# Optimization experiments

Hardware: AMD Instinct MI355X
Metric: run time of the kernel (lower is better)

## Reference

```python
"""Bidirectional hybrid encoder trunk: DEPTH interleaved residual layers.

Layer i uses token mixer (i mod 2): 0 -> grouped Fourier mixing (FNet style,
real part of the 2-D DFT over (positions, group channels), then a linear map),
1 -> windowed grouped-query attention (+-128 tokens, rotary, per-head sink
logit, banded 128-token blocks). Every layer is followed by a PEER product-key
expert-retrieval channel mixer. Pre-RMSNorm before every sub-layer, plain
residual adds, one final RMSNorm.

Input  x: (BATCH, SEQ, D_MODEL) float32
Output  : (BATCH, SEQ, D_MODEL)
"""
import jax, jax.numpy as jnp
from jax import lax

D_MODEL = 2048
BATCH = 4
SEQ = 4096
DEPTH = 2

N_MIXERS = 2
N_FOURIER_LAYERS = (DEPTH + 1) // 2
N_ATTN_LAYERS = DEPTH // 2
FOURIER_GROUPS = 8
FOURIER_GROUP_WIDTH = D_MODEL // FOURIER_GROUPS
HEAD_DIM = 64
N_Q_HEADS = D_MODEL // HEAD_DIM
N_KV_HEADS = N_Q_HEADS // 4
Q_PER_KV = N_Q_HEADS // N_KV_HEADS
QKV_WIDTH = (N_Q_HEADS + 2 * N_KV_HEADS) * HEAD_DIM
WINDOW = 128
BLOCK = 128
ROPE_THETA = 10000.0
PEER_HEADS = 8
N_KEYS = 128
N_EXPERTS = N_KEYS * N_KEYS
PEER_QUERY_DIM = 256
PEER_HALF = PEER_QUERY_DIM // 2
PEER_TOPK = 16
PEER_CHUNK = 128
EPS = 1e-6
NEG_INF = -1e30


def rmsnorm(x, g):
    xf = x.astype(jnp.float32)
    y = xf * lax.rsqrt(jnp.mean(xf * xf, axis=-1, keepdims=True) + EPS)
    return (y * g.astype(jnp.float32)).astype(x.dtype)


def fourier_mixer(h, w_o):
    B, S, D = h.shape
    hg = h.astype(jnp.float32).reshape(B, S, FOURIER_GROUPS, FOURIER_GROUP_WIDTH)
    hg = jnp.transpose(hg, (0, 2, 1, 3))
    y = jnp.fft.fft2(hg, axes=(-2, -1), norm='ortho').real
    y = jnp.transpose(y, (0, 2, 1, 3)).reshape(B, S, D).astype(h.dtype)
    return y @ w_o


def rope(x, pos):
    hd = x.shape[-1]
    inv_freq = ROPE_THETA ** (-jnp.arange(0, hd, 2, dtype=jnp.float32) / hd)
    ang = pos[:, None] * inv_freq[None, :]
    cos = jnp.cos(ang)[None, :, None, :]
    sin = jnp.sin(ang)[None, :, None, :]
    xf = x.astype(jnp.float32)
    x1, x2 = xf[..., : hd // 2], xf[..., hd // 2:]
    out = jnp.concatenate([x1 * cos - x2 * sin, x2 * cos + x1 * sin], axis=-1)
    return out.astype(x.dtype)


def _band_windows(t, nb):
    B, S, KV, hd = t.shape
    tp = jnp.pad(t, ((0, 0), (BLOCK, BLOCK), (0, 0), (0, 0))).reshape(B, nb + 2, BLOCK, KV, hd)
    return jnp.concatenate([tp[:, :-2], tp[:, 1:-1], tp[:, 2:]], axis=2)


def windowed_gqa_mixer(h, w_qkv, w_o, sinks):
    B, S, D = h.shape
    nb = S // BLOCK
    qkv = h @ w_qkv
    q = qkv[..., : N_Q_HEADS * HEAD_DIM].reshape(B, S, N_Q_HEADS, HEAD_DIM)
    k = qkv[..., N_Q_HEADS * HEAD_DIM:(N_Q_HEADS + N_KV_HEADS) * HEAD_DIM].reshape(B, S, N_KV_HEADS, HEAD_DIM)
    v = qkv[..., (N_Q_HEADS + N_KV_HEADS) * HEAD_DIM:].reshape(B, S, N_KV_HEADS, HEAD_DIM)
    pos = jnp.arange(S, dtype=jnp.float32)
    q = rope(q, pos)
    k = rope(k, pos)
    qb = q.reshape(B, nb, BLOCK, N_KV_HEADS, Q_PER_KV, HEAD_DIM)
    kw = _band_windows(k, nb)
    vw = _band_windows(v, nb)
    scale = HEAD_DIM ** -0.5
    scores = jnp.einsum('bnqkgd,bnskd->bnkgqs', qb, kw).astype(jnp.float32) * scale
    qi = jnp.arange(BLOCK)[:, None]
    si = jnp.arange(3 * BLOCK)[None, :]
    band = jnp.abs(si - BLOCK - qi) <= WINDOW
    key_pos = jnp.arange(nb)[:, None] * BLOCK - BLOCK + jnp.arange(3 * BLOCK)[None, :]
    inside = (key_pos >= 0) & (key_pos < S)
    mask = band[None, :, :] & inside[:, None, :]
    scores = jnp.where(mask[None, :, None, None, :, :], scores, NEG_INF)
    sink = sinks.astype(jnp.float32).reshape(N_KV_HEADS, Q_PER_KV)[None, None, :, :, None, None]
    m = jnp.maximum(jnp.max(scores, axis=-1, keepdims=True), sink)
    p = jnp.exp(scores - m)
    p = p / (jnp.sum(p, axis=-1, keepdims=True) + jnp.exp(sink - m))
    out = jnp.einsum('bnkgqs,bnskd->bnqkgd', p.astype(vw.dtype), vw).reshape(B, S, D)
    return out @ w_o


def peer_mixer(h, w_q, sub_keys, u, v):
    B, S, D = h.shape
    T = B * S

    def chunk_fn(xc):
        C = xc.shape[0]
        q = (xc @ w_q).reshape(C, PEER_HEADS, 2, PEER_HALF)
        s = jnp.einsum('chpd,hpkd->chpk', q, sub_keys).astype(jnp.float32)
        s1, i1 = lax.top_k(s[:, :, 0], PEER_TOPK)
        s2, i2 = lax.top_k(s[:, :, 1], PEER_TOPK)
        cand = (s1[..., :, None] + s2[..., None, :]).reshape(C, PEER_HEADS, PEER_TOPK * PEER_TOPK)
        cidx = (i1[..., :, None] * N_KEYS + i2[..., None, :]).reshape(C, PEER_HEADS, PEER_TOPK * PEER_TOPK)
        top, sel = lax.top_k(cand, PEER_TOPK)
        eidx = jnp.take_along_axis(cidx, sel, axis=-1)
        g = jax.nn.softmax(top, axis=-1)
        u_sel = jnp.take(u, eidx, axis=0)
        a = jax.nn.gelu(jnp.einsum('chkd,cd->chk', u_sel, xc).astype(jnp.float32))
        v_sel = jnp.take(v, eidx, axis=0)
        return jnp.einsum('chk,chkd->cd', (g * a).astype(xc.dtype), v_sel)

    out = lax.map(chunk_fn, h.reshape(T // PEER_CHUNK, PEER_CHUNK, D))
    return out.reshape(B, S, D)


def setup_inputs(seed: int = 0) -> dict:
    key = jax.random.key(seed)
    ks = jax.random.split(key, 13)
    f32 = jnp.float32
    sd = D_MODEL ** -0.5
    x = jax.random.normal(ks[0], (BATCH, SEQ, D_MODEL), f32)
    mix_norm = 1.0 + 0.02 * jax.random.normal(ks[1], (DEPTH, D_MODEL), f32)
    ffn_norm = 1.0 + 0.02 * jax.random.normal(ks[2], (DEPTH, D_MODEL), f32)
    fourier_w_o = jax.random.normal(ks[3], (N_FOURIER_LAYERS, D_MODEL, D_MODEL), f32) * sd
    attn_w_qkv = jax.random.normal(ks[4], (N_ATTN_LAYERS, D_MODEL, QKV_WIDTH), f32) * sd
    attn_w_o = jax.random.normal(ks[5], (N_ATTN_LAYERS, D_MODEL, D_MODEL), f32) * sd
    attn_sinks = 0.5 * jax.random.normal(ks[6], (N_ATTN_LAYERS, N_Q_HEADS), f32)
    peer_w_q = jax.random.normal(ks[7], (DEPTH, D_MODEL, PEER_HEADS * PEER_QUERY_DIM), f32) * sd
    peer_sub_keys = jax.random.normal(ks[8], (DEPTH, PEER_HEADS, 2, N_KEYS, PEER_HALF), f32) * PEER_HALF ** -0.5
    peer_u = jax.random.normal(ks[9], (DEPTH, N_EXPERTS, D_MODEL), f32) * sd
    peer_v = jax.random.normal(ks[10], (DEPTH, N_EXPERTS, D_MODEL), f32) * (PEER_HEADS * PEER_TOPK) ** -0.5
    final_norm = 1.0 + 0.02 * jax.random.normal(ks[11], (D_MODEL,), f32)
    return {"x": x, "mix_norm": mix_norm, "ffn_norm": ffn_norm, "fourier_w_o": fourier_w_o,
            "attn_w_qkv": attn_w_qkv, "attn_w_o": attn_w_o, "attn_sinks": attn_sinks,
            "peer_w_q": peer_w_q, "peer_sub_keys": peer_sub_keys, "peer_u": peer_u,
            "peer_v": peer_v, "final_norm": final_norm}


def reference(x, mix_norm, ffn_norm, fourier_w_o, attn_w_qkv, attn_w_o, attn_sinks,
              peer_w_q, peer_sub_keys, peer_u, peer_v, final_norm):
    for i in range(DEPTH):
        h = rmsnorm(x, mix_norm[i])
        j = i // N_MIXERS
        if i % N_MIXERS == 0:
            x = x + fourier_mixer(h, fourier_w_o[j])
        else:
            x = x + windowed_gqa_mixer(h, attn_w_qkv[j], attn_w_o[j], attn_sinks[j])
        h = rmsnorm(x, ffn_norm[i])
        x = x + peer_mixer(h, peer_w_q[i], peer_sub_keys[i], peer_u[i], peer_v[i])
    return rmsnorm(x, final_norm)
```

## Files before the change

### kernel.hip

```cpp
#include <hip/hip_runtime.h>
#include <hip/hip_cooperative_groups.h>
namespace cg = cooperative_groups;
#include <cstdio>
#include <cstdint>
#include <cmath>

constexpr int DM = 2048, NB = 4, SEQ = 4096, T = NB * SEQ;
constexpr int FG = 8, FW = 256;
constexpr int HD = 64, NQH = 32, NKVH = 8, QKVW = 3072;
constexpr int PH = 8, NKEYS = 128, NEXP = 16384, PTOPK = 16;
constexpr float EPS = 1e-6f;
namespace pg8 {
#define PG8_LAS __attribute__((address_space(3)))
typedef unsigned short bf16_t;
typedef short bf16x8 __attribute__((ext_vector_type(8)));
typedef float f32x4 __attribute__((ext_vector_type(4)));
typedef unsigned u32x4 __attribute__((ext_vector_type(4)));
constexpr int BM = 256, BK = 64, HALF = 128, HTB = HALF * BK * 2  , STAGE_BYTES = 8 * HTB, NXCD = 8, WGM = 8;

__host__ __device__ __forceinline__ int lds_byte(int r, int c) { const int st = (r >> 4) * 2 + (c >> 5), rr = r & 15, cc = c & 31, ob = rr * 64 + cc * 2; return st * 1024 + (ob ^ (((ob >> 9) & 1) << 5)); }
__host__ __device__ __forceinline__ void stage_rc(int b, int& R, int& C) { const int st = b / 1024, sb = b % 1024, swz = sb ^ (((sb >> 9) & 1) << 5); R = (st >> 1) * 16 + swz / 64; C = (st & 1) * 32 + (swz % 64) / 2; }
__host__ __device__ __forceinline__ int perm32(int rho) { const int n = rho >> 4, i = rho & 15; return 8 * (i >> 2) + 4 * n + (i & 3); }

struct Unit { int pm, pn; };
struct Gemm { const bf16_t* A; const bf16_t* Bt; int M, N, K; };

struct StaticOrder {
    int nM, nN, nwg, G, c;
    __host__ __device__ void init(int M, int N, int G_, int c_) { nM = M / BM; nN = N / BM; nwg = nM * nN; G = G_; c = c_; }
    __host__ __device__ bool next(int i, Unit& u) const {
        const long L = (long)i * G + c; if (L >= nwg) return false;
        int wgid = (int)L; { const int q = nwg / NXCD, r = nwg % NXCD, xcd = wgid % NXCD, off = wgid / NXCD; wgid = (xcd < r ? xcd * (q + 1) : r * (q + 1) + (xcd - r) * q) + off; }
        const int nig = WGM * nN, gid = wgid / nig, fm = gid * WGM, gsz = (nM - fm) < WGM ? (nM - fm) : WGM;
        u.pm = fm + ((wgid % nig) % gsz); u.pn = (wgid % nig) / gsz; return true;
    }
    __device__ __forceinline__ void a_ready(const Unit&) const {}
    __device__ __forceinline__ void done(const Unit&) const {}
};

__device__ __forceinline__ unsigned cvt_pk_bf16(float lo, float hi) { unsigned r; asm volatile("v_cvt_pk_bf16_f32 %0, %1, %2" : "=v"(r) : "v"(lo), "v"(hi)); return r; }
typedef float f32x2 __attribute__((ext_vector_type(2)));
__device__ __forceinline__ u32x4 pack8(const f32x4 v0, const f32x4 v1) { u32x4 w; w.x = cvt_pk_bf16(v0[0], v0[1]); w.y = cvt_pk_bf16(v0[2], v0[3]); w.z = cvt_pk_bf16(v1[0], v1[1]); w.w = cvt_pk_bf16(v1[2], v1[3]); return w; }
struct EpiZt {
    static constexpr bool PERM = true, AFTER_DRAIN = false; bf16_t* Zt;
    __device__ __forceinline__ void operator()(const f32x4 (&acc)[2][2][4][2], const Unit& u, int wr, int wc, int fr, int fq) const {
        const int part = u.pm, j0 = u.pn * BM, bg = j0 >> 12, s0 = (j0 & 4095) + wc * 32 + 8 * fq;
        bf16_t* base = Zt + ((size_t)(bg * 256 + wr * 64 + fr) * 8192 + part * 4096 + s0);
#pragma unroll
        for (int ai = 0; ai < 2; ++ai)
#pragma unroll
            for (int m = 0; m < 4; ++m)
#pragma unroll
                for (int bj = 0; bj < 2; ++bj) *(u32x4*)(base + (ai * HALF + m * 16) * 8192 + bj * HALF) = pack8(acc[ai][bj][m][0], acc[ai][bj][m][1]);
    }
};
struct EpiY {
    static constexpr bool PERM = true, AFTER_DRAIN = false; bf16_t* Y;
    __device__ __forceinline__ void operator()(const f32x4 (&acc)[2][2][4][2], const Unit& u, int wr, int wc, int fr, int fq) const {
        const int bg = u.pn, b = bg >> 3, g = bg & 7;
        bf16_t* base = Y + ((size_t)(b * 4096 + u.pm * BM + wr * 64 + fr) * 2048 + g * 256 + wc * 32 + 8 * fq);
#pragma unroll
        for (int ai = 0; ai < 2; ++ai)
#pragma unroll
            for (int m = 0; m < 4; ++m)
#pragma unroll
                for (int bj = 0; bj < 2; ++bj) *(u32x4*)(base + (ai * HALF + m * 16) * 2048 + bj * HALF) = pack8(acc[ai][bj][m][0], acc[ai][bj][m][1]);
    }
};
struct EpiRes {
    static constexpr bool PERM = true, AFTER_DRAIN = false; const float* R; float* out; bf16_t* xb; float* ssq;
    __device__ __forceinline__ void operator()(const f32x4 (&acc)[2][2][4][2], const Unit& u, int wr, int wc, int fr, int fq) const {
        const int row0 = u.pm * BM + wr * 64 + fr; const size_t off0 = (size_t)row0 * 2048 + u.pn * BM + wc * 32 + 8 * fq;
        const float* Rb = R + off0; float* Ob = out + off0; bf16_t* Xb = xb + off0; float* Sb = ssq + row0;
#pragma unroll
        for (int ai = 0; ai < 2; ++ai)
#pragma unroll
            for (int m = 0; m < 4; ++m) { const int ro = (ai * HALF + m * 16) * 2048; float ss = 0.f;
#pragma unroll
                for (int bj = 0; bj < 2; ++bj) {
                    const f32x4 r0 = *(const f32x4*)(Rb + ro + bj * HALF), r1 = *(const f32x4*)(Rb + ro + bj * HALF + 4);
                    const f32x4 o0 = acc[ai][bj][m][0] + r0, o1 = acc[ai][bj][m][1] + r1;
                    *(f32x4*)(Ob + ro + bj * HALF) = o0; *(f32x4*)(Ob + ro + bj * HALF + 4) = o1;
                    *(u32x4*)(Xb + ro + bj * HALF) = pack8(o0, o1);
                    ss += (o0[0] * o0[0] + o0[1] * o0[1]) + (o0[2] * o0[2] + o0[3] * o0[3]) + (o1[0] * o1[0] + o1[1] * o1[1]) + (o1[2] * o1[2] + o1[3] * o1[3]); }
                ss += __shfl_xor(ss, 16); ss += __shfl_xor(ss, 32);
                if (fq == 0) unsafeAtomicAdd(Sb + ai * HALF + m * 16, ss);
                asm volatile("" ::: "memory"); }
    }
};
struct EpiScale {
    static constexpr bool PERM = true, AFTER_DRAIN = false; bf16_t* O; const float* ssq;
    __device__ __forceinline__ void operator()(const f32x4 (&acc)[2][2][4][2], const Unit& u, int wr, int wc, int fr, int fq) const {
        const int row0 = u.pm * BM + wr * 64 + fr;
        bf16_t* base = O + ((size_t)row0 * 2048 + u.pn * BM + wc * 32 + 8 * fq); const float* Sb = ssq + row0;
#pragma unroll
        for (int ai = 0; ai < 2; ++ai)
#pragma unroll
            for (int m = 0; m < 4; ++m) { const float rs = rsqrtf(Sb[ai * HALF + m * 16] * (1.f / 2048.f) + 1e-6f);
#pragma unroll
                for (int bj = 0; bj < 2; ++bj) *(u32x4*)(base + (ai * HALF + m * 16) * 2048 + bj * HALF) = pack8(acc[ai][bj][m][0] * rs, acc[ai][bj][m][1] * rs); }
    }
};
struct EpiQK {
    static constexpr bool PERM = true, AFTER_DRAIN = false; bf16_t* Q; bf16_t* K; const float* ssq; const float* rope; float qscale;
    __device__ __forceinline__ void operator()(const f32x4 (&acc)[2][2][4][2], const Unit& u, int wr, int wc, int fr, int fq) const {
        const int row0 = u.pm * BM + wr * 64 + fr; const bool isq = u.pn < 8;
        const int cl = wc * 32 + 8 * fq;
        bf16_t* base = isq ? (Q + ((size_t)row0 * 2048 + u.pn * BM + cl)) : (K + ((size_t)row0 * 512 + (u.pn - 8) * BM + cl));
        const int ld = isq ? 2048 : 512; const float sc = isq ? qscale : 1.f;
        const float* rp = rope + (size_t)(row0 & 4095) * 64 + (cl & 63);
        const float* Sb = ssq + row0;
#pragma unroll
        for (int ai = 0; ai < 2; ++ai)
#pragma unroll
            for (int m = 0; m < 4; ++m) { const int ro = ai * HALF + m * 16; const float rs = rsqrtf(Sb[ro] * (1.f / 2048.f) + 1e-6f) * sc;
                const f32x4 t0 = *(const f32x4*)(rp + (size_t)ro * 64), t1 = *(const f32x4*)(rp + (size_t)ro * 64 + 4);
#pragma unroll
                for (int bj = 0; bj < 2; ++bj) {
                    const f32x4 a = acc[ai][bj][m][0] * rs, b = acc[ai][bj][m][1] * rs; f32x4 oa, ob;
// ... 96 lines not shown
            PG8_LDB(B1, 0, 1); PG8_STAGE(PG8_SB(0, 0), b2, voffB);
            PG8_BAR; PG8_WAIT_L(0); PG8_MMA(0, 1, At, B1); PG8_BAR;
            PG8_LDA(At, 0, 1); PG8_STAGE(PG8_SA(0, 0), a2, voffA);
            PG8_BAR; PG8_WAIT_L(0); PG8_MMA(1, 0, At, B0); PG8_BAR; PG8_SCHED;
            PG8_STAGE(PG8_SB(0, 1), b2 + hstep, voffB);
            PG8_WAIT_V(6); PG8_BAR; PG8_MMA(1, 1, At, B1); PG8_BAR;
            PG8_LDB(B0, 1, 0); PG8_SCHED; PG8_LDA(At, 1, 0); PG8_STAGE(PG8_SA(0, 1), a2 + hstep, voffA);
            PG8_WAIT_L(8); PG8_BAR; PG8_WAIT_L(0); PG8_MMA(0, 0, At, B0); PG8_BAR; PG8_SCHED;
            PG8_LDB(B1, 1, 1); PG8_STAGE(PG8_SB(1, 0), b3, voffB);
            PG8_BAR; PG8_WAIT_L(0); PG8_MMA(0, 1, At, B1); PG8_BAR;
            PG8_LDA(At, 1, 1); PG8_STAGE(PG8_SA(1, 0), a3, voffA);
            PG8_BAR; PG8_WAIT_L(0); PG8_MMA(1, 0, At, B0); PG8_BAR; PG8_SCHED;
            PG8_STAGE(PG8_SB(1, 1), b3 + hstep, voffB);
            PG8_WAIT_V(6); PG8_BAR; PG8_MMA(1, 1, At, B1); PG8_BAR;
            }
        }
        if constexpr (ALIGN_EPI) { if (wr == 0) PG8_BAR; }
        if constexpr (!Epi::AFTER_DRAIN) { E(acc, cur, wr, wc, fr, fq); S.done(cur); }
        if (!has_next) break;
#pragma unroll
        for (int a = 0; a < 2; ++a)
#pragma unroll
            for (int b = 0; b < 2; ++b)
#pragma unroll
                for (int m = 0; m < 4; ++m)
#pragma unroll
                    for (int n = 0; n < 2; ++n) acc[a][b][m][n] = (f32x4){0.f, 0.f, 0.f, 0.f};
        cur = nxt; cA = nA; cB = nB; ++ui;
        if constexpr (ALIGN_EPI) { if (wr == 1) PG8_BAR; }
    }
    PG8_WAIT_V(0);
    if constexpr (!ALIGN_EPI) { if (wr == 0) PG8_BAR; }
    PG8_BAR;
    if constexpr (Epi::AFTER_DRAIN) { E.fused(acc, cur, wr, wc, fr, fq, lds, wid, lane); S.done(cur); }
#undef PG8_SA
#undef PG8_SB
#undef PG8_STAGE
#undef PG8_LDA
#undef PG8_LDB
#undef PG8_MMA
#undef PG8_WAIT_V
#undef PG8_WAIT_L
#undef PG8_BAR
#undef PG8_SCHED
}
}
#define GAS __attribute__((address_space(1)))
#define LAS __attribute__((address_space(3)))
typedef unsigned short bf16;
typedef unsigned v4u __attribute__((ext_vector_type(4)));
typedef unsigned v2u __attribute__((ext_vector_type(2)));
typedef float f32x4 __attribute__((ext_vector_type(4)));
constexpr int NWAVES = 8;
constexpr int LDS_BYTES = 147456;
constexpr size_t MiB = 1u << 20;
constexpr size_t WS_CTL = 0, CTL_BYTES = 1 * MiB;
constexpr size_t WS_SSQ_A = 256 * 1024, WS_SSQ_B = 320 * 1024, WS_SSQ_C = 384 * 1024;
constexpr size_t WS_WCS = 1 * MiB, WS_ROPE = 2 * MiB, WS_KEYS = 3 * MiB;
constexpr size_t WS_WOF = 8 * MiB, WS_WQKV = 16 * MiB, WS_WOA = 28 * MiB, WS_WQ0 = 36 * MiB, WS_WQ1 = 44 * MiB;
constexpr size_t WS_CS = 64 * MiB;
constexpr size_t WS_U0 = 128 * MiB, WS_V0 = 192 * MiB, WS_U1 = 256 * MiB, WS_V1 = 320 * MiB;
constexpr size_t WS_XG = 384 * MiB, WS_XB = 384 * MiB;
constexpr size_t WS_ZT = 448 * MiB;
constexpr size_t WS_Y = 576 * MiB;
constexpr size_t WS_Q = 448 * MiB;
constexpr size_t WS_EI = 640 * MiB, WS_GW = 648 * MiB;
constexpr size_t WS_QB = 448 * MiB, WS_KB = 512 * MiB, WS_VT = 528 * MiB, WS_O = 576 * MiB;

__device__ __forceinline__ unsigned f2bf(float f) { unsigned u = __builtin_bit_cast(unsigned, f); return (u + 0x7fffu + ((u >> 16) & 1u)) >> 16; }
__device__ __forceinline__ unsigned pk2(float lo, float hi) { return f2bf(lo) | (f2bf(hi) << 16); }

struct Args { const float* in[12]; float* out; unsigned char* ws; int ph_lo, ph_hi; };

__device__ __forceinline__ int qkv_row(int n) { if (n >= 2560) return n; const int d = n & 63, pc = (d < 32) ? 2 * d : 2 * (d - 32) + 1; return (n & ~63) + pc; }
template <int MODE>
__device__ __forceinline__ void transpose_item(const float* W, int K, int N, const float* gain, bf16* WT, LAS float* scr, int item, int lane) {
    const int nblk = N / 32, kb = item / nblk, nb = item % nblk, k0 = 64 * kb, n0 = 32 * nb;
#pragma unroll 8
    for (int i = 0; i < 32; ++i) { const int kk = 2 * i + (lane >> 5); float v = W[(size_t)(k0 + kk) * N + n0 + (lane & 31)]; if (gain) v *= gain[k0 + kk]; scr[kk * 33 + (lane & 31)] = v; }
    asm volatile("s_waitcnt lgkmcnt(0)" ::: "memory");
    const int c = lane & 7;
#pragma unroll
    for (int j = 0; j < 4; ++j) { const int n = (lane >> 3) + 8 * j; const LAS float* s = scr + (8 * c) * 33 + n;
        v4u o; o.x = pk2(s[0 * 33], s[1 * 33]); o.y = pk2(s[2 * 33], s[3 * 33]); o.z = pk2(s[4 * 33], s[5 * 33]); o.w = pk2(s[6 * 33], s[7 * 33]);
        const int row = (MODE == 1) ? qkv_row(n0 + n) : (n0 + n);
        *(v4u*)(WT + (size_t)row * K + k0 + 8 * c) = o; }
    asm volatile("s_waitcnt lgkmcnt(0)" ::: "memory");
}
__device__ __forceinline__ float wsum(float v) {
#pragma unroll
    for (int o = 1; o < 64; o <<= 1) v += __shfl_xor(v, o);
    return v;
}
__device__ __forceinline__ void cvt_stream(const float* src, bf16* dst, size_t n8, size_t gtid, size_t ngt) {
    for (size_t i = gtid; i < n8; i += ngt) {
        const f32x4 a = *(const f32x4*)(src + i * 8), b = *(const f32x4*)(src + i * 8 + 4);
        v4u o; o.x = pk2(a[0], a[1]); o.y = pk2(a[2], a[3]); o.z = pk2(b[0], b[1]); o.w = pk2(b[2], b[3]);
        *(v4u*)(dst + i * 8) = o;
    }
}
__device__ __forceinline__ void cvt_stream8(const float* src, unsigned char* dst, size_t n16, size_t gtid, size_t ngt, float scale) {
    for (size_t i = gtid; i < n16; i += ngt) {
        v4u o;
#pragma unroll
        for (int q = 0; q < 4; ++q) { f32x4 a = *(const f32x4*)(src + i * 16 + 4 * q) * scale;
#pragma unroll
            for (int e = 0; e < 4; ++e) a[e] = fminf(fmaxf(a[e], -448.f), 448.f);
            int w = 0; w = __builtin_amdgcn_cvt_pk_fp8_f32(a[0], a[1], w, false); w = __builtin_amdgcn_cvt_pk_fp8_f32(a[2], a[3], w, true); o[q] = (unsigned)w; }
        *(v4u*)(dst + i * 16) = o;
    }
}
typedef float f32x16 __attribute__((ext_vector_type(16)));
typedef short s16x8 __attribute__((ext_vector_type(8)));
typedef __bf16 bf16x2_t __attribute__((ext_vector_type(2)));
__device__ __forceinline__ unsigned ordf(float f) { const unsigned u = __float_as_uint(f); return (u & 0x80000000u) ? ~u : (u | 0x80000000u); }
__device__ __forceinline__ float unordf(unsigned u) { return __uint_as_float((u & 0x80000000u) ? (u & 0x7fffffffu) : ~u); }
__device__ __forceinline__ unsigned umax_(unsigned a, unsigned b) { return a > b ? a : b; }
#define DPPU(v, ctrl) ((unsigned)__builtin_amdgcn_update_dpp(0, (int)(v), (ctrl), 0xf, 0xf, true))
#define DPPF(v, ctrl) __int_as_float(__builtin_amdgcn_update_dpp(0, __float_as_int(v), (ctrl), 0xf, 0xf, true))
__device__ __forceinline__ unsigned max32(unsigned v) {
    v = umax_(v, DPPU(v, 0xB1)); v = umax_(v, DPPU(v, 0x4E)); v = umax_(v, DPPU(v, 0x141)); v = umax_(v, DPPU(v, 0x140));
    const auto r = __builtin_amdgcn_permlane16_swap(v, v, false, false);
    return umax_(r[0], r[1]);
}
__device__ __forceinline__ float sum16(float v) {
    v += DPPF(v, 0xB1); v += DPPF(v, 0x4E); v += DPPF(v, 0x141); v += DPPF(v, 0x140); return v;
}
__device__ __forceinline__ unsigned bperm(unsigned v, int srclane) { return (unsigned)__builtin_amdgcn_ds_bpermute(srclane << 2, (int)v); }
__device__ __forceinline__ unsigned top16_of4(unsigned p0, unsigned p1, unsigned p2, unsigned p3, int c15) {
    unsigned W = 0u;
    for (int it = 0; it < 16; ++it) {
        const unsigned m = max32(umax_(umax_(p0, p1), umax_(p2, p3)));
        W = (c15 == it) ? m : W;
        p0 = (p0 == m) ? 0u : p0; p1 = (p1 == m) ? 0u : p1; p2 = (p2 == m) ? 0u : p2; p3 = (p3 == m) ? 0u : p3;
    }
    return W;
}
__device__ __forceinline__ unsigned top16_of2(unsigned p0, unsigned p1, int c15) {
    unsigned W = 0u;
    for (int it = 0; it < 16; ++it) {
        const unsigned m = max32(umax_(p0, p1));
        W = (c15 == it) ? m : W;
        p0 = (p0 == m) ? 0u : p0; p1 = (p1 == m) ? 0u : p1;
    }
    return W;
}
__device__ __forceinline__ void topk_unit(const bf16* q, const bf16* keys, int* EI, float* GW, int t0, int h, int lane) {
    const int c = lane & 31, hi = lane >> 5, c15 = lane & 15, hbase = lane & 32;
    int f0 = 0, f1 = 0;
    { int cnt = 0;
#pragma unroll
      for (int i = 0; i < 16; ++i)
#pragma unroll
        for (int j = 0; j < 16; ++j) if ((i + 1) * (j + 1) <= 16) { f0 = (cnt == c) ? (i * 16 + j) : f0; f1 = (cnt == c + 32) ? (i * 16 + j) : f1; ++cnt; } }
    unsigned W[2][16];
#pragma unroll
    for (int p = 0; p < 2; ++p) {
        f32x16 acc[4];
#pragma unroll
        for (int kb = 0; kb < 4; ++kb)
#pragma unroll
            for (int r = 0; r < 16; ++r) acc[kb][r] = 0.f;
        const bf16* qp = q + (size_t)(t0 + c) * 2048 + h * 256 + p * 128 + hi * 8;
// ... 164 lines not shown
        const int key0 = q0 - 128 + 32 * kt;
        if (key0 < 0 || key0 >= 4096) continue;
        s16x8 kf[4]; s16x4 va[2][2][2];
#pragma unroll
        for (int ks = 0; ks < 4; ++ks) kf[ks] = *(const s16x8*)(kbase + (size_t)key0 * 512 + ks * 16);
#pragma unroll
        for (int db = 0; db < 2; ++db)
#pragma unroll
            for (int s = 0; s < 2; ++s) { const bf16* vp = vbase + (size_t)db * 32 * 16384 + key0 + 16 * s; va[db][s][0] = *(const s16x4*)vp; va[db][s][1] = *(const s16x4*)(vp + 8); }
        f32x16 sa;
#pragma unroll
        for (int r = 0; r < 16; ++r) sa[r] = 0.f;
#pragma unroll
        for (int ks = 0; ks < 4; ++ks) sa = __builtin_amdgcn_mfma_f32_32x32x16_bf16(kf[ks], qf[ks], sa, 0, 0, 0);
        if (kt == 0 || kt == 8) {
            const int dbase = key0 - (q0 + c) + 4 * hi;
#pragma unroll
            for (int r = 0; r < 16; ++r) { const int d = dbase + (r & 3) + 8 * (r >> 2); if (d < -128 || d > 128) sa[r] = -1e30f; }
        }
        float mx = sa[0];
#pragma unroll
        for (int r = 1; r < 16; ++r) mx = fmaxf(mx, sa[r]);
        { const auto rr = __builtin_amdgcn_permlane32_swap(__float_as_uint(mx), __float_as_uint(mx), false, false); mx = fmaxf(__uint_as_float(rr[0]), __uint_as_float(rr[1])); }
        const float mn = fmaxf(m, mx), alpha = __builtin_amdgcn_exp2f(m - mn);
        m = mn;
        float ps = 0.f;
#pragma unroll
        for (int r = 0; r < 16; ++r) { sa[r] = __builtin_amdgcn_exp2f(sa[r] - mn); ps += sa[r]; }
        l = l * alpha + ps;
#pragma unroll
        for (int r = 0; r < 16; ++r) { o0[r] *= alpha; o1[r] *= alpha; }
        s16x8 pf[2];
#pragma unroll
        for (int s = 0; s < 2; ++s) { v4u w; w.x = cvt_pk_bf16_(sa[8 * s + 0], sa[8 * s + 1]); w.y = cvt_pk_bf16_(sa[8 * s + 2], sa[8 * s + 3]); w.z = cvt_pk_bf16_(sa[8 * s + 4], sa[8 * s + 5]); w.w = cvt_pk_bf16_(sa[8 * s + 6], sa[8 * s + 7]);
            pf[s] = __builtin_bit_cast(s16x8, w); }
#pragma unroll
        for (int s = 0; s < 2; ++s) {
            const s16x8 v0 = __builtin_shufflevector(va[0][s][0], va[0][s][1], 0, 1, 2, 3, 4, 5, 6, 7), v1 = __builtin_shufflevector(va[1][s][0], va[1][s][1], 0, 1, 2, 3, 4, 5, 6, 7);
            o0 = __builtin_amdgcn_mfma_f32_32x32x16_bf16(v0, pf[s], o0, 0, 0, 0);
            o1 = __builtin_amdgcn_mfma_f32_32x32x16_bf16(v1, pf[s], o1, 0, 0, 0);
        }
    }
    { const auto rr = __builtin_amdgcn_permlane32_swap(__float_as_uint(l), __float_as_uint(l), false, false); l = __uint_as_float(rr[0]) + __uint_as_float(rr[1]); }
    const float il = 1.f / l;
    bf16* op = O + (tb + q0 + c) * 2048 + hq * 64 + 4 * hi;
#pragma unroll
    for (int g = 0; g < 4; ++g) {
        v2u w0, w1;
        w0.x = cvt_pk_bf16_(o0[4 * g + 0] * il, o0[4 * g + 1] * il); w0.y = cvt_pk_bf16_(o0[4 * g + 2] * il, o0[4 * g + 3] * il);
        w1.x = cvt_pk_bf16_(o1[4 * g + 0] * il, o1[4 * g + 1] * il); w1.y = cvt_pk_bf16_(o1[4 * g + 2] * il, o1[4 * g + 3] * il);
        *(v2u*)(op + 8 * g) = w0; *(v2u*)(op + 32 + 8 * g) = w1;
    }
}
enum { PH_PRO = 0, PH_G1 = 1, PH_G2 = 2, PH_G3 = 3, PH_Q0 = 4, PH_PE0 = 5, PH_QKV = 6, PH_ATT = 7, PH_WO = 8, PH_Q1 = 9, PH_PE1 = 10, PH_END = 11 };
__global__ void __launch_bounds__(NWAVES * 64, 2) mega(Args a) {
    extern __shared__ __attribute__((aligned(16))) unsigned char lds_raw[];
    LAS unsigned char* lds = (LAS unsigned char*)lds_raw;
    cg::grid_group grid = cg::this_grid();
    const int tid = threadIdx.x, lane = tid & 63, wave = __builtin_amdgcn_readfirstlane(tid >> 6);
    const int G = gridDim.x, bx = blockIdx.x;
    unsigned char* ws = a.ws;
    const int lo = a.ph_lo, hi = a.ph_hi;
#define IN(k) (lo <= (k) && (k) < hi)
#define SEAM(k) do { if (IN(k) && IN((k) + 1)) grid.sync(); } while (0)
    if (IN(PH_PRO)) {
        const int gw = bx * NWAVES + wave, NGW = G * NWAVES;
        const size_t gtid = (size_t)bx * (NWAVES * 64) + tid, ngt = (size_t)G * NWAVES * 64;
        LAS float* scr = (LAS float*)(lds + wave * 16384);
        {
            constexpr int I_SQ = (DM / 64) * (DM / 32), I_QKV = (DM / 64) * (QKVW / 32);
            constexpr int NITEMS = 4 * I_SQ + I_QKV;
            for (int it = gw; it < NITEMS; it += NGW) {
                int r = it;
                if (r < I_SQ) { transpose_item<0>(a.in[3], DM, DM, nullptr, (bf16*)(ws + WS_WOF), scr, r, lane); continue; } r -= I_SQ;
                if (r < I_SQ) { transpose_item<0>(a.in[5], DM, DM, nullptr, (bf16*)(ws + WS_WOA), scr, r, lane); continue; } r -= I_SQ;
                if (r < I_SQ) { transpose_item<0>(a.in[7], DM, DM, a.in[2], (bf16*)(ws + WS_WQ0), scr, r, lane); continue; } r -= I_SQ;
                if (r < I_SQ) { transpose_item<0>(a.in[7] + (size_t)DM * DM, DM, DM, a.in[2] + DM, (bf16*)(ws + WS_WQ1), scr, r, lane); continue; } r -= I_SQ;
                transpose_item<1>(a.in[4], DM, QKVW, a.in[1] + DM, (bf16*)(ws + WS_WQKV), scr, r, lane);
            }
        }
        for (int row = gw; row < T; row += NGW) {
            const f32x4* xr = (const f32x4*)(a.in[0] + (size_t)row * DM) + lane;
            const f32x4* gr = (const f32x4*)a.in[1] + lane;
            f32x4 v[8]; float s = 0.f;
#pragma unroll
            for (int j = 0; j < 8; ++j) { v[j] = xr[64 * j]; s += (v[j][0] * v[j][0] + v[j][1] * v[j][1]) + (v[j][2] * v[j][2] + v[j][3] * v[j][3]); }
            const float r = rsqrtf(wsum(s) * (1.f / DM) + EPS);
            const int b = row >> 12, sp = row & 4095;
#pragma unroll
            for (int j = 0; j < 8; ++j) { const f32x4 gg = gr[64 * j]; v2u o; o.x = pk2(v[j][0] * r * gg[0], v[j][1] * r * gg[1]); o.y = pk2(v[j][2] * r * gg[2], v[j][3] * r * gg[3]);
                *(v2u*)((bf16*)(ws + WS_XG) + ((size_t)((b * 8 + j) * 4096 + sp) * 256 + 4 * lane)) = o; }
        }
        for (size_t i = gtid; i < (size_t)4096 * 8192 / 8; i += ngt) {
            const int k = (int)(i >> 10), c0 = (int)(i & 1023) * 8, part = c0 >> 12, s0 = c0 & 4095;
            float v[8];
#pragma unroll
            for (int e = 0; e < 8; ++e) { const int m = (k * (s0 + e)) & 4095; const float rev = (float)m * (1.f / 4096.f); v[e] = (part ? __builtin_amdgcn_sinf(rev) : __builtin_amdgcn_cosf(rev)) * (1.f / 64.f); }
            v4u o; o.x = pk2(v[0], v[1]); o.y = pk2(v[2], v[3]); o.z = pk2(v[4], v[5]); o.w = pk2(v[6], v[7]);
            *(v4u*)((bf16*)(ws + WS_CS) + i * 8) = o;
        }
        for (size_t i = gtid; i < (size_t)512 * 256 / 8; i += ngt) {
            const int n = (int)(i >> 5), c0 = (int)(i & 31) * 8, part = n >> 8, l = n & 255;
            float v[8];
#pragma unroll
            for (int e = 0; e < 8; ++e) { const int m = (l * (c0 + e)) & 255; const float rev = (float)m * (1.f / 256.f); v[e] = (part ? -__builtin_amdgcn_sinf(rev) : __builtin_amdgcn_cosf(rev)) * (1.f / 16.f); }
            v4u o; o.x = pk2(v[0], v[1]); o.y = pk2(v[2], v[3]); o.z = pk2(v[4], v[5]); o.w = pk2(v[6], v[7]);
            *(v4u*)((bf16*)(ws + WS_WCS) + i * 8) = o;
        }
        for (size_t i = gtid; i < (size_t)4096 * 32; i += ngt) {
            const int pos = (int)(i >> 5), fi = (int)(i & 31);
            const double inv = exp2(-(double)fi * (13.287712379549449 / 32.0));
            double sn, cs; sincos((double)pos * inv, &sn, &cs);
            ((float*)(ws + WS_ROPE))[2 * i] = (float)cs; ((float*)(ws + WS_ROPE))[2 * i + 1] = (float)sn;
        }
        cvt_stream8(a.in[9], ws + WS_U0, (size_t)NEXP * DM / 16, gtid, ngt, 1024.f);
        cvt_stream8(a.in[10], ws + WS_V0, (size_t)NEXP * DM / 16, gtid, ngt, 256.f);
        cvt_stream8(a.in[9] + (size_t)NEXP * DM, ws + WS_U1, (size_t)NEXP * DM / 16, gtid, ngt, 1024.f);
        cvt_stream8(a.in[10] + (size_t)NEXP * DM, ws + WS_V1, (size_t)NEXP * DM / 16, gtid, ngt, 256.f);
        cvt_stream(a.in[8], (bf16*)(ws + WS_KEYS), (size_t)2 * PH * 2 * 128 * 128 / 8, gtid, ngt);
    }
    SEAM(PH_PRO);
    if (IN(PH_G1)) {
        int Kq = FW; asm volatile("" : "+s"(Kq));
        pg8::Gemm g{(const pg8::bf16_t*)(ws + WS_WCS), (const pg8::bf16_t*)(ws + WS_XG), 512, T * FG, Kq}; pg8::StaticOrder S; S.init(512, T * FG, G, bx);
        pg8::EpiZt E{(pg8::bf16_t*)(ws + WS_ZT)};
        pg8::gemm_phase<pg8::EpiZt, pg8::StaticOrder, true, true>(lds, g, S, E);
    }
    SEAM(PH_G1);
    if (IN(PH_G2)) {
        pg8::Gemm g{(const pg8::bf16_t*)(ws + WS_CS), (const pg8::bf16_t*)(ws + WS_ZT), 4096, 8192, 8192}; pg8::StaticOrder S; S.init(4096, 8192, G, bx);
        pg8::EpiY E{(pg8::bf16_t*)(ws + WS_Y)};
        pg8::gemm_phase<pg8::EpiY, pg8::StaticOrder, true, true>(lds, g, S, E);
    }
    SEAM(PH_G2);
    if (IN(PH_G3)) {
        pg8::Gemm g{(const pg8::bf16_t*)(ws + WS_Y), (const pg8::bf16_t*)(ws + WS_WOF), T, DM, DM}; pg8::StaticOrder S; S.init(T, DM, G, bx);
        pg8::EpiRes E{a.in[0], a.out, (pg8::bf16_t*)(ws + WS_XB), (float*)(ws + WS_SSQ_A)};
        pg8::gemm_phase<pg8::EpiRes, pg8::StaticOrder, true, true>(lds, g, S, E);
    }
    SEAM(PH_G3);
#define PEER_LAYER(L) do { \
        const int pq = L ? PH_Q1 : PH_Q0, ppe = L ? PH_PE1 : PH_PE0; \
        if (IN(pq)) { \
            pg8::Gemm g{(const pg8::bf16_t*)(ws + WS_XB), (const pg8::bf16_t*)(ws + (L ? WS_WQ1 : WS_WQ0)), T, DM, DM}; pg8::StaticOrder S; S.init(T, DM, G, bx); \
            pg8::EpiScale E{(pg8::bf16_t*)(ws + WS_Q), (const float*)(ws + (L ? WS_SSQ_C : WS_SSQ_A))}; \
            pg8::gemm_phase<pg8::EpiScale, pg8::StaticOrder, true, true>(lds, g, S, E); \
        } \
        SEAM(pq); \
        if (IN(ppe)) { \
            const bf16* keys = (const bf16*)(ws + WS_KEYS) + (size_t)L * PH * 2 * 128 * 128; \
            for (int u = bx; u < T / 32; u += G) topk_unit((const bf16*)(ws + WS_Q), keys, (int*)(ws + WS_EI), (float*)(ws + WS_GW), u * 32, wave, lane); \
            __syncthreads(); \
            for (int u = bx; u < T / 32; u += G) \
                for (int i = 0; i < 4; ++i) \
                    peer_token(a.out, a.in[2] + L * DM, (const int*)(ws + WS_EI), (const float*)(ws + WS_GW), (const unsigned char*)(ws + (L ? WS_U1 : WS_U0)), (const unsigned char*)(ws + (L ? WS_V1 : WS_V0)), \
                               (bf16*)(ws + WS_XB), (float*)(ws + WS_SSQ_B), L ? a.in[11] : nullptr, u * 32 + wave * 4 + i, lane); \
        } \
    } while (0)
    PEER_LAYER(0);
    SEAM(PH_PE0);
    if (IN(PH_QKV)) {
        {
            pg8::Gemm g{(const pg8::bf16_t*)(ws + WS_XB), (const pg8::bf16_t*)(ws + WS_WQKV), T, 2560, DM}; pg8::StaticOrder S; S.init(T, 2560, G, bx);
            pg8::EpiQK E{(pg8::bf16_t*)(ws + WS_QB), (pg8::bf16_t*)(ws + WS_KB), (const float*)(ws + WS_SSQ_B), (const float*)(ws + WS_ROPE), 0.125f * 1.4426950408889634f};
            pg8::gemm_phase<pg8::EpiQK, pg8::StaticOrder, true, true>(lds, g, S, E);
        }
        if (bx >= G / 2) {
            pg8::Gemm g{(const pg8::bf16_t*)(ws + WS_WQKV) + (size_t)2560 * DM, (const pg8::bf16_t*)(ws + WS_XB), 512, T, DM}; pg8::StaticOrder S; S.init(512, T, G / 2, bx - G / 2);
            pg8::EpiVt E{(pg8::bf16_t*)(ws + WS_VT), (const float*)(ws + WS_SSQ_B)};
            pg8::gemm_phase<pg8::EpiVt, pg8::StaticOrder, true, true>(lds, g, S, E);
        }
    }
    SEAM(PH_QKV);
    if (IN(PH_ATT)) {
        for (int vb = bx; vb < 256; vb += G) {
        const int bkv = vb >> 3, chunk = vb & 7, b = bkv >> 3, kvh = bkv & 7;
        for (int i = 0; i < 8; ++i)
            attn_task((const bf16*)(ws + WS_QB), (const bf16*)(ws + WS_KB), (const bf16*)(ws + WS_VT), (bf16*)(ws + WS_O), a.in[6], b, kvh * 4 + (wave & 3), (chunk * 8 + i) * 64 + (wave >> 2) * 32, lane);
        }
    }
    SEAM(PH_ATT);
    if (IN(PH_WO)) {
        pg8::Gemm g{(const pg8::bf16_t*)(ws + WS_O), (const pg8::bf16_t*)(ws + WS_WOA), T, DM, DM}; pg8::StaticOrder S; S.init(T, DM, G, bx);
// ... 46 lines not shown
```

Before: 4.560 ms.

## Replace dense 4096-point DFT GEMM with Cooley-Tukey 16x256 split plus radix-16 pass

The sequence-axis DFT, previously a dense 4096x8192x8192 GEMM against a cos/sin matrix, is factored into a radix-16 butterfly phase with twiddles followed by a small 256-point DFT GEMM over a reshaped layout. This removes most of the O(N^2) FLOPs of the second Fourier GEMM, at the cost of an extra memory-bound pass and an additional bf16 rounding step. Grid-wide syncs after the prologue are also replaced by a custom hierarchical per-XCD atomic barrier meant to lower synchronization cost.

```diff
diff --git a/kernel.hip b/kernel.hip
--- a/kernel.hip
+++ b/kernel.hip
@@ -42,29 +42,29 @@
 typedef float f32x2 __attribute__((ext_vector_type(2)));
 __device__ __forceinline__ u32x4 pack8(const f32x4 v0, const f32x4 v1) { u32x4 w; w.x = cvt_pk_bf16(v0[0], v0[1]); w.y = cvt_pk_bf16(v0[2], v0[3]); w.z = cvt_pk_bf16(v1[0], v1[1]); w.w = cvt_pk_bf16(v1[2], v1[3]); return w; }
 struct EpiZt {
-    static constexpr bool PERM = true, AFTER_DRAIN = false; bf16_t* Zt;
+    static constexpr bool PERM = true, AFTER_DRAIN = false; bf16_t* Zp;
     __device__ __forceinline__ void operator()(const f32x4 (&acc)[2][2][4][2], const Unit& u, int wr, int wc, int fr, int fq) const {
-        const int part = u.pm, j0 = u.pn * BM, bg = j0 >> 12, s0 = (j0 & 4095) + wc * 32 + 8 * fq;
-        bf16_t* base = Zt + ((size_t)(bg * 256 + wr * 64 + fr) * 8192 + part * 4096 + s0);
+        const int part = u.pm, bgs2 = u.pn;
+        bf16_t* base = Zp + ((size_t)(bgs2 * 256 + wr * 64 + fr) * 512 + part * 256 + wc * 32 + 8 * fq);
 #pragma unroll
         for (int ai = 0; ai < 2; ++ai)
 #pragma unroll
             for (int m = 0; m < 4; ++m)
 #pragma unroll
-                for (int bj = 0; bj < 2; ++bj) *(u32x4*)(base + (ai * HALF + m * 16) * 8192 + bj * HALF) = pack8(acc[ai][bj][m][0], acc[ai][bj][m][1]);
+                for (int bj = 0; bj < 2; ++bj) *(u32x4*)(base + (ai * HALF + m * 16) * 512 + bj * HALF) = pack8(acc[ai][bj][m][0], acc[ai][bj][m][1]);
     }
 };
 struct EpiY {
     static constexpr bool PERM = true, AFTER_DRAIN = false; bf16_t* Y;
     __device__ __forceinline__ void operator()(const f32x4 (&acc)[2][2][4][2], const Unit& u, int wr, int wc, int fr, int fq) const {
-        const int bg = u.pn, b = bg >> 3, g = bg & 7;
-        bf16_t* base = Y + ((size_t)(b * 4096 + u.pm * BM + wr * 64 + fr) * 2048 + g * 256 + wc * 32 + 8 * fq);
+        const int bg = u.pn >> 4, k2 = u.pn & 15, b = bg >> 3, g = bg & 7;
+        bf16_t* base = Y + ((size_t)(b * 4096 + (wr * 64 + fr) * 16 + k2) * 2048 + g * 256 + wc * 32 + 8 * fq);
 #pragma unroll
         for (int ai = 0; ai < 2; ++ai)
 #pragma unroll
             for (int m = 0; m < 4; ++m)
 #pragma unroll
-                for (int bj = 0; bj < 2; ++bj) *(u32x4*)(base + (ai * HALF + m * 16) * 2048 + bj * HALF) = pack8(acc[ai][bj][m][0], acc[ai][bj][m][1]);
+                for (int bj = 0; bj < 2; ++bj) *(u32x4*)(base + (size_t)(ai * HALF + m * 16) * 16 * 2048 + bj * HALF) = pack8(acc[ai][bj][m][0], acc[ai][bj][m][1]);
     }
 };
 struct EpiRes {
@@ -267,13 +267,14 @@
 typedef unsigned v2u __attribute__((ext_vector_type(2)));
 typedef float f32x4 __attribute__((ext_vector_type(4)));
 constexpr int NWAVES = 8;
-constexpr int LDS_BYTES = 147456;
+constexpr int LDS_BYTES = 147456, LDSCTL_OFF = 131072;
+constexpr int CW_BAR = 4096;
 constexpr size_t MiB = 1u << 20;
 constexpr size_t WS_CTL = 0, CTL_BYTES = 1 * MiB;
 constexpr size_t WS_SSQ_A = 256 * 1024, WS_SSQ_B = 320 * 1024, WS_SSQ_C = 384 * 1024;
 constexpr size_t WS_WCS = 1 * MiB, WS_ROPE = 2 * MiB, WS_KEYS = 3 * MiB;
 constexpr size_t WS_WOF = 8 * MiB, WS_WQKV = 16 * MiB, WS_WOA = 28 * MiB, WS_WQ0 = 36 * MiB, WS_WQ1 = 44 * MiB;
-constexpr size_t WS_CS = 64 * MiB;
+constexpr size_t WS_A2 = 64 * MiB, WS_TW = 65 * MiB;
 constexpr size_t WS_U0 = 128 * MiB, WS_V0 = 192 * MiB, WS_U1 = 256 * MiB, WS_V1 = 320 * MiB;
 constexpr size_t WS_XG = 384 * MiB, WS_XB = 384 * MiB;
 constexpr size_t WS_ZT = 448 * MiB;
@@ -324,6 +325,73 @@
             int w = 0; w = __builtin_amdgcn_cvt_pk_fp8_f32(a[0], a[1], w, false); w = __builtin_amdgcn_cvt_pk_fp8_f32(a[2], a[3], w, true); o[q] = (unsigned)w; }
         *(v4u*)(dst + i * 16) = o;
     }
+}
+#define XB_TMO      128
+#define XB_XCNT(j)  (256  + 64 * (j))
+#define XB_XSUB(j)  (1280 + 64 * (j))
+#define XB_XGEN(j)  (2304 + 64 * (j))
+#define XB_TOP      3328
+#define XB_TOPGEN   3392
+#define XCD_BAR_WORDS 3456
+#define XB_SPIN_CAP (1u << 18)
+
+__device__ __forceinline__ unsigned xb_ld(unsigned* p)              { return __hip_atomic_load(p, __ATOMIC_RELAXED, __HIP_MEMORY_SCOPE_AGENT); }
+__device__ __forceinline__ unsigned xb_add(unsigned* p, unsigned v) { return __hip_atomic_fetch_add(p, v, __ATOMIC_RELAXED, __HIP_MEMORY_SCOPE_AGENT); }
+__device__ __forceinline__ unsigned xb_xcc_id() { return (unsigned)__builtin_amdgcn_s_getreg((3 << 11) | 20) & 0xFu; }
+#define XB_SPIN(cond, bar) do { unsigned _sp = 0; while (cond) { __builtin_amdgcn_s_sleep(1); \
+    if ((++_sp & 255u) == 0u) { if (xb_ld(&(bar)[XB_TMO])) break; if (_sp > XB_SPIN_CAP) { atomicAdd(&(bar)[XB_TMO], 1u); break; } } } } while (0)
+
+struct XcdBarrier {
+    unsigned* bar; unsigned x;
+    volatile LAS unsigned* st;
+};
+
+__device__ __forceinline__ XcdBarrier xcd_barrier_post(unsigned* bar, volatile LAS unsigned* st) {
+    XcdBarrier b; b.bar = bar; b.x = xb_xcc_id(); b.st = st;
+    if (threadIdx.x == 0) (void)xb_add(&bar[XB_XCNT(b.x)], 1u);
+    return b;
+}
+__device__ __forceinline__ void xcd_barrier_complete(unsigned* bar, unsigned x, unsigned& nloc, unsigned& nx) {
+    const unsigned G = gridDim.x * gridDim.y * gridDim.z;
+    unsigned sum, cnt, mine, sp = 0u;
+    for (;;) {
+        sum = 0u; cnt = 0u; mine = 0u;
+#pragma unroll
+        for (unsigned j = 0; j < 16; ++j) { const unsigned c = xb_ld(&bar[XB_XCNT(j)]); sum += c; cnt += (c > 0u) ? 1u : 0u; mine = (j == x) ? c : mine; }
+        if (sum == G) break;
+        __builtin_amdgcn_s_sleep(1);
+        if ((++sp & 255u) == 0u) { if (xb_ld(&bar[XB_TMO])) break; if (sp > XB_SPIN_CAP) { atomicAdd(&bar[XB_TMO], 1u); break; } }
+    }
+    nloc = mine > 0u ? mine : 1u; nx = cnt > 0u ? cnt : 1u;
+}
+
+__device__ __forceinline__ void xcd_barrier(const XcdBarrier& b) {
+    asm volatile("s_waitcnt vmcnt(0)" ::: "memory");
+    __syncthreads();
+    if (threadIdx.x == 0) {
+        unsigned* bar = b.bar;
+        __builtin_amdgcn_s_waitcnt(0);
+        unsigned nloc = b.st[0], nx = b.st[1];
+        if (nloc == 0u) { xcd_barrier_complete(bar, b.x, nloc, nx); b.st[0] = nloc; b.st[1] = nx; }
+        const unsigned old = xb_add(&bar[XB_XSUB(b.x)], 1u);
+        const unsigned gen = old / nloc;
+        if (old + 1u == (gen + 1u) * nloc) {
+            __builtin_amdgcn_fence(__ATOMIC_RELEASE, "agent");
+            asm volatile("s_waitcnt vmcnt(0)" ::: "memory");
+            const unsigned og = xb_add(&bar[XB_TOP], 1u);
+            const unsigned tg = og / nx;
+            if (og + 1u == (tg + 1u) * nx) xb_add(&bar[XB_TOPGEN], 1u);
+            else XB_SPIN(xb_ld(&bar[XB_TOPGEN]) == tg, bar);
+            __builtin_amdgcn_fence(__ATOMIC_ACQUIRE, "agent");
+            xb_add(&bar[XB_XGEN(b.x)], 1u);
+            asm volatile("s_waitcnt vmcnt(0)" ::: "memory");
+        } else {
+            XB_SPIN(xb_ld(&bar[XB_XGEN(b.x)]) == gen, bar);
+            __builtin_amdgcn_fence(__ATOMIC_ACQUIRE, "agent");
+            asm volatile("s_waitcnt vmcnt(0)" ::: "memory");
+        }
+    }
+    __syncthreads();
 }
 typedef float f32x16 __attribute__((ext_vector_type(16)));
 typedef short s16x8 __attribute__((ext_vector_type(8)));
@@ -594,7 +662,49 @@
         *(v2u*)(op + 8 * g) = w0; *(v2u*)(op + 32 + 8 * g) = w1;
     }
 }
-enum { PH_PRO = 0, PH_G1 = 1, PH_G2 = 2, PH_G3 = 3, PH_Q0 = 4, PH_PE0 = 5, PH_QKV = 6, PH_ATT = 7, PH_WO = 8, PH_Q1 = 9, PH_PE1 = 10, PH_END = 11 };
+typedef float fx2 __attribute__((ext_vector_type(2)));
+__device__ __forceinline__ fx2 bf2_(unsigned w) { fx2 r; r[0] = __uint_as_float(w << 16); r[1] = __uint_as_float(w & 0xffff0000u); return r; }
+__device__ __forceinline__ void fft16_item(bf16* Zp, const float* tw, int bg, int l, int s1h, int lane) {
+    const int s1 = s1h * 128 + 2 * lane;
+    bf16* base = Zp + ((size_t)(bg * 16) * 256 + l) * 512 + s1;
+    fx2 zr[16], zi[16];
+#pragma unroll
+    for (int s2 = 0; s2 < 16; ++s2) { zr[s2] = bf2_(*(const unsigned*)(base + (size_t)s2 * 256 * 512)); zi[s2] = bf2_(*(const unsigned*)(base + (size_t)s2 * 256 * 512 + 256)); }
+    fx2 er[16], ei[16];
+#pragma unroll
+    for (int d = 0; d < 4; ++d) {
+        const fx2 ar = zr[d], ai_ = zi[d], br = zr[4 + d], bi = zi[4 + d], cr = zr[8 + d], ci = zi[8 + d], dr = zr[12 + d], di = zi[12 + d];
+        const fx2 s0r = ar + cr, s0i = ai_ + ci, s1r = ar - cr, s1i = ai_ - ci, s2r = br + dr, s2i = bi + di, s3r = br - dr, s3i = bi - di;
+        er[0 * 4 + d] = s0r + s2r; ei[0 * 4 + d] = s0i + s2i;
+        er[1 * 4 + d] = s1r + s3i; ei[1 * 4 + d] = s1i - s3r;
+        er[2 * 4 + d] = s0r - s2r; ei[2 * 4 + d] = s0i - s2i;
+        er[3 * 4 + d] = s1r - s3i; ei[3 * 4 + d] = s1i + s3r;
+    }
+#pragma unroll
+    for (int a = 1; a < 4; ++a)
+#pragma unroll
+        for (int d = 1; d < 4; ++d) {
+            const float ang = 6.283185307179586f * (float)(a * d) / 16.f; const float c = __builtin_cosf(ang), sn = __builtin_sinf(ang);
+            const fx2 xr = er[a * 4 + d], xi = ei[a * 4 + d];
+            er[a * 4 + d] = xr * c + xi * sn; ei[a * 4 + d] = xi * c - xr * sn;
+        }
+#pragma unroll
+    for (int a = 0; a < 4; ++a) {
+        const fx2 ar = er[a * 4 + 0], ai_ = ei[a * 4 + 0], br = er[a * 4 + 1], bi = ei[a * 4 + 1], cr = er[a * 4 + 2], ci = ei[a * 4 + 2], dr = er[a * 4 + 3], di = ei[a * 4 + 3];
+        const fx2 s0r = ar + cr, s0i = ai_ + ci, s1r = ar - cr, s1i = ai_ - ci, s2r = br + dr, s2i = bi + di, s3r = br - dr, s3i = bi - di;
+        fx2 Dr[4], Di[4];
+        Dr[0] = s0r + s2r; Di[0] = s0i + s2i; Dr[1] = s1r + s3i; Di[1] = s1i - s3r; Dr[2] = s0r - s2r; Di[2] = s0i - s2i; Dr[3] = s1r - s3i; Di[3] = s1i + s3r;
+#pragma unroll
+        for (int b = 0; b < 4; ++b) {
+            const int k2 = a + 4 * b;
+            const f32x4 t0 = *(const f32x4*)(tw + (size_t)(k2 * 256 + s1) * 2);
+            const fx2 cc = (fx2){t0[0], t0[2]}, ss = (fx2){t0[1], t0[3]};
+            const fx2 hr = Dr[b] * cc + Di[b] * ss, hi_ = Di[b] * cc - Dr[b] * ss;
+            *(unsigned*)(base + (size_t)k2 * 256 * 512) = pk2(hr[0], hr[1]); *(unsigned*)(base + (size_t)k2 * 256 * 512 + 256) = pk2(hi_[0], hi_[1]);
+        }
+    }
+}
+enum { PH_PRO = 0, PH_G1 = 1, PH_S1 = 2, PH_G2 = 3, PH_G3 = 4, PH_Q0 = 5, PH_PE0 = 6, PH_QKV = 7, PH_ATT = 8, PH_WO = 9, PH_Q1 = 10, PH_PE1 = 11, PH_END = 12 };
 __global__ void __launch_bounds__(NWAVES * 64, 2) mega(Args a) {
     extern __shared__ __attribute__((aligned(16))) unsigned char lds_raw[];
     LAS unsigned char* lds = (LAS unsigned char*)lds_raw;
@@ -603,8 +713,12 @@
     const int G = gridDim.x, bx = blockIdx.x;
     unsigned char* ws = a.ws;
     const int lo = a.ph_lo, hi = a.ph_hi;
+    volatile LAS unsigned* MISC = (volatile LAS unsigned*)(lds + LDSCTL_OFF);
+    if (tid < 16) MISC[tid] = 0u;
+    __syncthreads();
+    XcdBarrier xbar = xcd_barrier_post((unsigned*)(ws + WS_CTL) + CW_BAR, MISC + 8);
 #define IN(k) (lo <= (k) && (k) < hi)
-#define SEAM(k) do { if (IN(k) && IN((k) + 1)) grid.sync(); } while (0)
+#define SEAM(k) do { if (IN(k) && IN((k) + 1)) { if ((k) == PH_PRO) grid.sync(); else xcd_barrier(xbar); } } while (0)
     if (IN(PH_PRO)) {
         const int gw = bx * NWAVES + wave, NGW = G * NWAVES;
         const size_t gtid = (size_t)bx * (NWAVES * 64) + tid, ngt = (size_t)G * NWAVES * 64;
@@ -633,13 +747,17 @@
             for (int j = 0; j < 8; ++j) { const f32x4 gg = gr[64 * j]; v2u o; o.x = pk2(v[j][0] * r * gg[0], v[j][1] * r * gg[1]); o.y = pk2(v[j][2] * r * gg[2], v[j][3] * r * gg[3]);
                 *(v2u*)((bf16*)(ws + WS_XG) + ((size_t)((b * 8 + j) * 4096 + sp) * 256 + 4 * lane)) = o; }
         }
-        for (size_t i = gtid; i < (size_t)4096 * 8192 / 8; i += ngt) {
-            const int k = (int)(i >> 10), c0 = (int)(i & 1023) * 8, part = c0 >> 12, s0 = c0 & 4095;
+        for (size_t i = gtid; i < (size_t)256 * 512 / 8; i += ngt) {
+            const int k1 = (int)(i >> 6), c0 = (int)(i & 63) * 8, part = c0 >> 8, s0 = c0 & 255;
             float v[8];
 #pragma unroll
-            for (int e = 0; e < 8; ++e) { const int m = (k * (s0 + e)) & 4095; const float rev = (float)m * (1.f / 4096.f); v[e] = (part ? __builtin_amdgcn_sinf(rev) : __builtin_amdgcn_cosf(rev)) * (1.f / 64.f); }
+            for (int e = 0; e < 8; ++e) { const int m = (k1 * (s0 + e)) & 255; const float rev = (float)m * (1.f / 256.f); v[e] = (part ? __builtin_amdgcn_sinf(rev) : __builtin_amdgcn_cosf(rev)) * (1.f / 64.f); }
             v4u o; o.x = pk2(v[0], v[1]); o.y = pk2(v[2], v[3]); o.z = pk2(v[4], v[5]); o.w = pk2(v[6], v[7]);
-            *(v4u*)((bf16*)(ws + WS_CS) + i * 8) = o;
+            *(v4u*)((bf16*)(ws + WS_A2) + i * 8) = o;
+        }
+        for (size_t i = gtid; i < (size_t)16 * 256; i += ngt) {
+            const int k2 = (int)(i >> 8), s1 = (int)(i & 255); const float rev = (float)(k2 * s1) * (1.f / 4096.f);
+            ((float*)(ws + WS_TW))[2 * i] = __builtin_amdgcn_cosf(rev); ((float*)(ws + WS_TW))[2 * i + 1] = __builtin_amdgcn_sinf(rev);
         }
         for (size_t i = gtid; i < (size_t)512 * 256 / 8; i += ngt) {
             const int n = (int)(i >> 5), c0 = (int)(i & 31) * 8, part = n >> 8, l = n & 255;
@@ -669,8 +787,13 @@
         pg8::gemm_phase<pg8::EpiZt, pg8::StaticOrder, true, true>(lds, g, S, E);
     }
     SEAM(PH_G1);
+    if (IN(PH_S1)) {
+        const int gw = bx * NWAVES + wave, NGW = G * NWAVES;
+        for (int it = gw; it < 32 * 256 * 2; it += NGW) fft16_item((bf16*)(ws + WS_ZT), (const float*)(ws + WS_TW), it >> 9, (it >> 1) & 255, it & 1, lane);
+    }
+    SEAM(PH_S1);
     if (IN(PH_G2)) {
-        pg8::Gemm g{(const pg8::bf16_t*)(ws + WS_CS), (const pg8::bf16_t*)(ws + WS_ZT), 4096, 8192, 8192}; pg8::StaticOrder S; S.init(4096, 8192, G, bx);
+        pg8::Gemm g{(const pg8::bf16_t*)(ws + WS_A2), (const pg8::bf16_t*)(ws + WS_ZT), 256, 131072, 512}; pg8::StaticOrder S; S.init(256, 131072, G, bx);
         pg8::EpiY E{(pg8::bf16_t*)(ws + WS_Y)};
         pg8::gemm_phase<pg8::EpiY, pg8::StaticOrder, true, true>(lds, g, S, E);
     }
```

Result: faster. 4.088 ms (-10.4%).
